# Kernel optimization log

Hardware: AMD Instinct MI355X
Metric: run time of the kernel (lower is better)

The kernel has to match this reference:

```python
"""Hybrid decoder trunk: DEPTH pre-RMSNorm residual layers, each = (parallel gated token-mixer block) + (conv-gated MLP), followed by a final RMSNorm.

Token-mixer block (Griffin-style parallel merge): h = RMSNorm(x); one combined input projection h @ w_in whose columns are partitioned into
  [gated-DeltaNet q|k|v (short-conv'd), decay logits, beta logits, output gate | Conformer GLU input | memory cross-attn queries | 3 branch gates].
  branch A: gated DeltaNet (causal short conv on q/k/v, L2-normed q/k, per-head decay, chunked delta rule, per-head gated RMSNorm) -> D_MODEL
  branch B: Conformer conv module (GLU -> causal depthwise conv w=31 -> LayerNorm -> swish -> pointwise) -> D_MODEL
  branch C: 4-head cross-attention into mem (B, 256, D_MODEL) -> D_MODEL
  merged = sum_i sigmoid(gate_i) * y_i (per channel), x += merged @ w_o.
Channel mixer: x += W_down(silu(causal_dwconv3(W_g h)) * W_v h), h = RMSNorm(x).

Inputs: x (BATCH, SEQ, D_MODEL), mem (BATCH, 256, D_MODEL), per-layer parameters stacked on a leading DEPTH axis.
Output: (BATCH, SEQ, D_MODEL).
"""
import math
import jax, jax.numpy as jnp
from jax import lax

D_MODEL = 1024
BATCH = 4
SEQ = 4096
DEPTH = 2

MEM_LEN = 256
EPS = 1e-6
GDN_HEADS = 4
GDN_DK = 128
GDN_DV = 128
GDN_CONV = 4
GDN_CHUNK = 64
QK_A = GDN_HEADS * GDN_DK
V_A = GDN_HEADS * GDN_DV
QKV_A = 2 * QK_A + V_A
CONV_CH = 512
CONV_K = 31
XA_HEADS = 4
XA_DH = 128
XA_W = XA_HEADS * XA_DH
N_BRANCH = 3
FFN_DIM = 2816
FFN_CONV = 3
IN_DIM = QKV_A + GDN_HEADS + GDN_HEADS + V_A + 2 * CONV_CH + XA_W + N_BRANCH * D_MODEL


def _split_points():
    p0 = QKV_A
    p1 = p0 + GDN_HEADS
    p2 = p1 + GDN_HEADS
    p3 = p2 + V_A
    p4 = p3 + 2 * CONV_CH
    p5 = p4 + XA_W
    return [p0, p1, p2, p3, p4, p5]


def rmsnorm(x, w):
    xf = x.astype(jnp.float32)
    y = xf * lax.rsqrt(jnp.mean(xf * xf, axis=-1, keepdims=True) + EPS)
    return (y * w.astype(jnp.float32)).astype(x.dtype)


def layernorm(x, w, b):
    xf = x.astype(jnp.float32)
    mu = jnp.mean(xf, axis=-1, keepdims=True)
    var = jnp.mean(jnp.square(xf - mu), axis=-1, keepdims=True)
    y = (xf - mu) * lax.rsqrt(var + EPS)
    return (y * w.astype(jnp.float32) + b.astype(jnp.float32)).astype(x.dtype)


def causal_dwconv(x, w):
    K, C = w.shape
    return lax.conv_general_dilated(
        x, w[:, None, :].astype(x.dtype), window_strides=(1,), padding=[(K - 1, 0)],
        dimension_numbers=('NWC', 'WIO', 'NWC'), feature_group_count=C)


def l2norm(x):
    xf = x.astype(jnp.float32)
    return xf * lax.rsqrt(jnp.sum(xf * xf, axis=-1, keepdims=True) + EPS)


def gated_delta_rule(q, k, v, g, beta):
    """Chunked gated delta rule. q,k: (B,S,H,dk) L2-normed; v: (B,S,H,dv);
    g: (B,S,H) per-step log decay (<= 0); beta: (B,S,H) in (0,1). Returns (B,S,H,dv) float32.
    S_t = exp(g_t) S_{t-1} (I - beta_t k_t k_t^T) + beta_t k_t v_t^T ; o_t = S_t^T q_t / sqrt(dk)."""
    Bn, Sn, H, dk = q.shape
    dv = v.shape[-1]
    C = GDN_CHUNK
    N = Sn // C
    f32 = jnp.float32

    def chunk(t):
        t = t.astype(f32).reshape((Bn, N, C, H) + t.shape[3:])
        return jnp.swapaxes(t, 2, 3)

    q = chunk(q) * (dk ** -0.5)
    k = chunk(k)
    v = chunk(v)
    beta = chunk(beta)
    g = jnp.cumsum(chunk(g), axis=-1)
    idx = jnp.arange(C)
    causal = idx[:, None] >= idx[None, :]
    strict = idx[:, None] > idx[None, :]
    decay = jnp.exp(jnp.where(causal, g[..., :, None] - g[..., None, :], -jnp.inf))
    kb = k * beta[..., None]
    A = jnp.where(strict, jnp.einsum('bnhid,bnhjd->bnhij', kb, k) * decay, 0.0)
    eye = jnp.eye(C, dtype=f32)
    T = lax.linalg.triangular_solve(eye + A, jnp.broadcast_to(eye, A.shape), left_side=True, lower=True)
    u = jnp.einsum('bnhij,bnhje->bnhie', T, v * beta[..., None])
    w = jnp.einsum('bnhij,bnhjd->bnhid', T, kb * jnp.exp(g)[..., None])
    qk = jnp.where(causal, jnp.einsum('bnhid,bnhjd->bnhij', q, k) * decay, 0.0)
    q_dec = q * jnp.exp(g)[..., None]
    g_last = g[..., -1]
    k_dec = k * jnp.exp(g_last[..., None] - g)[..., None]

    def step(state, inp):
        qd_c, kd_c, u_c, w_c, qk_c, gl_c = inp
        v_new = u_c - jnp.einsum('bhcd,bhde->bhce', w_c, state)
        o = jnp.einsum('bhcd,bhde->bhce', qd_c, state) + jnp.einsum('bhij,bhje->bhie', qk_c, v_new)
        state = state * jnp.exp(gl_c)[..., None, None] + jnp.einsum('bhcd,bhce->bhde', kd_c, v_new)
        return state, o

    xs = tuple(jnp.moveaxis(t, 1, 0) for t in (q_dec, k_dec, u, w, qk, g_last))
    s0 = jnp.zeros((Bn, H, dk, dv), f32)
    _, o = lax.scan(step, s0, xs)
    return jnp.transpose(o, (1, 0, 3, 2, 4)).reshape(Bn, Sn, H, dv)


def setup_inputs(seed: int = 0) -> dict:
    key = jax.random.key(seed)
    ks = jax.random.split(key, 32)
    f32 = jnp.float32
    L = DEPTH

    def nrm(k, shape, fan_in):
        return jax.random.normal(k, shape, f32) * (fan_in ** -0.5)

    def gain(k, shape):
        return 1.0 + 0.02 * jax.random.normal(k, shape, f32)

    def bias(k, shape):
        return 0.02 * jax.random.normal(k, shape, f32)

    dt = jnp.exp(jax.random.uniform(ks[5], (L, GDN_HEADS), f32, math.log(1e-3), math.log(1e-1)))
    return {
        'x': jax.random.normal(ks[0], (BATCH, SEQ, D_MODEL), f32),
        'mem': jax.random.normal(ks[1], (BATCH, MEM_LEN, D_MODEL), f32),
        'norm_mix': gain(ks[2], (L, D_MODEL)),
        'w_in': nrm(ks[3], (L, D_MODEL, IN_DIM), D_MODEL),
        'gdn_conv_w': nrm(ks[4], (L, GDN_CONV, QKV_A), GDN_CONV),
        'gdn_dt_bias': dt + jnp.log(-jnp.expm1(-dt)),
        'gdn_a_log': jnp.log(jax.random.uniform(ks[6], (L, GDN_HEADS), f32, 1.0, 16.0)),
        'gdn_norm': gain(ks[7], (L, GDN_DV)),
        'w_gdn_out': nrm(ks[8], (L, V_A, D_MODEL), V_A),
        'cc_glu_b': bias(ks[9], (L, 2 * CONV_CH)),
        'cc_dw_w': nrm(ks[10], (L, CONV_K, CONV_CH), CONV_K),
        'cc_dw_b': bias(ks[11], (L, CONV_CH)),
        'cc_ln_w': gain(ks[12], (L, CONV_CH)),
        'cc_ln_b': bias(ks[13], (L, CONV_CH)),
        'w_cc_out': nrm(ks[14], (L, CONV_CH, D_MODEL), CONV_CH),
        'mem_norm': gain(ks[15], (L, D_MODEL)),
        'w_mem_kv': nrm(ks[16], (L, D_MODEL, 2 * XA_W), D_MODEL),
        'w_xa_out': nrm(ks[17], (L, XA_W, D_MODEL), XA_W),
        'gate_b': bias(ks[18], (L, N_BRANCH * D_MODEL)),
        'w_o': nrm(ks[19], (L, D_MODEL, D_MODEL), D_MODEL),
        'norm_ffn': gain(ks[20], (L, D_MODEL)),
        'w_up': nrm(ks[21], (L, D_MODEL, 2 * FFN_DIM), D_MODEL),
        'ffn_dw_w': nrm(ks[22], (L, FFN_CONV, FFN_DIM), FFN_CONV),
        'ffn_dw_b': bias(ks[23], (L, FFN_DIM)),
        'w_down': nrm(ks[24], (L, FFN_DIM, D_MODEL), FFN_DIM),
        'norm_final': gain(ks[25], (D_MODEL,)),
    }


def reference(x, mem, norm_mix, w_in, gdn_conv_w, gdn_dt_bias, gdn_a_log, gdn_norm, w_gdn_out,
              cc_glu_b, cc_dw_w, cc_dw_b, cc_ln_w, cc_ln_b, w_cc_out,
              mem_norm, w_mem_kv, w_xa_out, gate_b, w_o,
              norm_ffn, w_up, ffn_dw_w, ffn_dw_b, w_down, norm_final):
    Bn, Sn, D = x.shape
    Mn = mem.shape[1]
    dt = x.dtype
    f32 = jnp.float32
    for l in range(DEPTH):
        h = rmsnorm(x, norm_mix[l])
        proj = h @ w_in[l]
        qkv_a, a_a, b_a, z_a, glu_in, q_c, gate_logits = jnp.split(proj, _split_points(), axis=-1)

        qkv_a = jax.nn.silu(causal_dwconv(qkv_a, gdn_conv_w[l]))
        q_a, k_a, v_a = jnp.split(qkv_a, [QK_A, 2 * QK_A], axis=-1)
        q_a = l2norm(q_a.reshape(Bn, Sn, GDN_HEADS, GDN_DK))
        k_a = l2norm(k_a.reshape(Bn, Sn, GDN_HEADS, GDN_DK))
        v_a = v_a.reshape(Bn, Sn, GDN_HEADS, GDN_DV)
        g_a = -jnp.exp(gdn_a_log[l].astype(f32)) * jax.nn.softplus(a_a.astype(f32) + gdn_dt_bias[l].astype(f32))
        beta_a = jax.nn.sigmoid(b_a.astype(f32))
        o_a = gated_delta_rule(q_a, k_a, v_a, g_a, beta_a).astype(dt)
        o_a = rmsnorm(o_a, gdn_norm[l]) * jax.nn.silu(z_a.reshape(Bn, Sn, GDN_HEADS, GDN_DV))
        y_a = o_a.reshape(Bn, Sn, V_A) @ w_gdn_out[l]

        glu = glu_in + cc_glu_b[l]
        u = glu[..., :CONV_CH] * jax.nn.sigmoid(glu[..., CONV_CH:])
        u = causal_dwconv(u, cc_dw_w[l]) + cc_dw_b[l]
        u = jax.nn.silu(layernorm(u, cc_ln_w[l], cc_ln_b[l]))
        y_b = u @ w_cc_out[l]

        kv_m = rmsnorm(mem, mem_norm[l]) @ w_mem_kv[l]
        k_m = kv_m[..., :XA_W].reshape(Bn, Mn, XA_HEADS, XA_DH)
        v_m = kv_m[..., XA_W:].reshape(Bn, Mn, XA_HEADS, XA_DH)
        q_m = q_c.reshape(Bn, Sn, XA_HEADS, XA_DH)
        s = jnp.einsum('bshd,bmhd->bhsm', q_m, k_m).astype(f32) * (XA_DH ** -0.5)
        p = jax.nn.softmax(s, axis=-1).astype(dt)
        o_c = jnp.einsum('bhsm,bmhd->bshd', p, v_m).reshape(Bn, Sn, XA_W)
        y_c = o_c @ w_xa_out[l]

        gates = jax.nn.sigmoid((gate_logits + gate_b[l]).astype(f32)).astype(dt).reshape(Bn, Sn, N_BRANCH, D)
        merged = gates[..., 0, :] * y_a + gates[..., 1, :] * y_b + gates[..., 2, :] * y_c
        x = x + merged @ w_o[l]

        h = rmsnorm(x, norm_ffn[l])
        up = h @ w_up[l]
        g_f = causal_dwconv(up[..., :FFN_DIM], ffn_dw_w[l]) + ffn_dw_b[l]
        x = x + (jax.nn.silu(g_f) * up[..., FFN_DIM:]) @ w_down[l]
    return rmsnorm(x, norm_final)
```

## Files before the change

### kernel.hip

```cpp
#include <hip/hip_runtime.h>
#include <cstdio>
#include <cstdint>

typedef unsigned short bf16;
#define DI __device__ __forceinline__

constexpr int D = 1024, BATCH = 4, SEQ = 4096, M = BATCH * SEQ, DEPTH = 2, MEM = 256;
constexpr int IN_DIM = 6664, FF = 2816;
constexpr float EPS = 1e-6f;

DI float bf2f(bf16 v) { return __uint_as_float(((unsigned)v) << 16); }
DI bf16 f2bf(float f) { unsigned u = __float_as_uint(f); u += 0x7fffu + ((u >> 16) & 1u); return (bf16)(u >> 16); }
DI float sigm(float x) { return 1.f / (1.f + expf(-x)); }
DI float silu(float x) { return x * sigm(x); }
DI float wave_sum(float v) {
#pragma unroll
    for (int o = 1; o < 64; o <<= 1) v += __shfl_xor(v, o);
    return v;
}

__global__ void __launch_bounds__(256) k_rowprep(const float* __restrict__ x, bf16* __restrict__ xb, float* __restrict__ rowss, int rows) {
    const int row = blockIdx.x * 4 + (threadIdx.x >> 6), lane = threadIdx.x & 63;
    if (row >= rows) return;
    const float4* xr = (const float4*)(x + (size_t)row * D);
// ... 717 lines not shown
struct SchedFFN {
    const char* xb; const char* wup; int G, c;
    DI bool next(int i, GUnit& u) const {
        const int T = i * G + c; if (T >= 67 * 22) return false;
        pg8::tile_order(T, 67, 22, u.pm, u.pn); u.hrowsA = 124; u.shrink = 1; u.aux = 0; u.type = 0; u.lda = D; u.ldb = D; u.nt = 16;
        u.A = xb + ((long)u.pm * 248 - 2) * D * 2; u.B = wup + (size_t)u.pn * 256 * D * 2; return true;
    }
};
struct EpiFFN {
    const float* rowss; const float* cw; const float* cb; bf16* act;
    DI void operator()(const f32x4 (&acc)[2][2][4][2], const GUnit& u, int wr, int wc, int fr, int fq, int lane, int wid) const {
        const int c0 = 128 * u.pn + wc * 32 + 8 * fq;
        float w0[8], w1[8], w2[8], bb[8];
#pragma unroll
        for (int h = 0; h < 2; ++h) { const f32x4 a = *(const f32x4*)(cw + c0 + 4 * h), b = *(const f32x4*)(cw + FF + c0 + 4 * h), c = *(const f32x4*)(cw + 2 * FF + c0 + 4 * h), d = *(const f32x4*)(cb + c0 + 4 * h);
#pragma unroll
            for (int j = 0; j < 4; ++j) { w0[4 * h + j] = a[j]; w1[4 * h + j] = b[j]; w2[4 * h + j] = c[j]; bb[4 * h + j] = d[j]; } }
        float rr8[2][4];
#pragma unroll
        for (int ai = 0; ai < 2; ++ai)
#pragma unroll
            for (int m = 0; m < 4; ++m) { const int row = 248 * u.pm + 124 * ai + 62 * wr - 2 + 16 * m + fr; const int rc = row < 0 ? 0 : (row >= M ? M - 1 : row); rr8[ai][m] = rowss[rc]; }
#pragma unroll
        for (int ai = 0; ai < 2; ++ai)
#pragma unroll
            for (int m = 0; m < 4; ++m) rr8[ai][m] = rsqrtf(rr8[ai][m] * (1.f / D) + EPS);
#pragma unroll
        for (int ai = 0; ai < 2; ++ai) {
            const int base = 248 * u.pm + 124 * ai + 62 * wr - 2;
            float pg[8];
#pragma unroll
            for (int m = 0; m < 4; ++m) {
                const int row = base + 16 * m + fr;
                const float r = rr8[ai][m];
                float g[8], p1[8], p2[8];
#pragma unroll
                for (int n = 0; n < 2; ++n)
#pragma unroll
                    for (int j = 0; j < 4; ++j) g[4 * n + j] = acc[ai][0][m][n][j] * r;
#pragma unroll
                for (int q = 0; q < 8; ++q) {
                    const float pq = m > 0 ? pg[q] : 0.f;
                    p1[q] = row_ror<1>(fr == 15 ? pq : g[q]); p2[q] = row_ror<2>(fr >= 14 ? pq : g[q]);
                }
                const int s = row & (SEQ - 1);
                const bool ok = (16 * m + fr >= 2) && row < M;
                float o[8];
#pragma unroll
                for (int q = 0; q < 8; ++q) {
                    float y = bb[q] + w2[q] * g[q];
                    y += (s >= 1) ? w1[q] * p1[q] : 0.f; y += (s >= 2) ? w0[q] * p2[q] : 0.f;
                    const float v = acc[ai][1][m][q >> 2][q & 3] * r;
                    o[q] = y * fsigm(y) * v;
                }
                if (ok) { u32x4 w; w.x = cvt_pk_bf16(o[0], o[1]); w.y = cvt_pk_bf16(o[2], o[3]); w.z = cvt_pk_bf16(o[4], o[5]); w.w = cvt_pk_bf16(o[6], o[7]);
                    *(u32x4*)(act + (size_t)row * FF + c0) = w; }
#pragma unroll
                for (int q = 0; q < 8; ++q) pg[q] = g[q];
            }
        }
    }
};
DI void phase_final(const MkArgs& a) {
    const int tid = hw_tid(), lane = tid & 63, wave = __builtin_amdgcn_readfirstlane(tid >> 6), bx = opq_s(blockIdx.x);
    const int gw = bx * NWAVES + wave, NGW = gridDim.x * NWAVES;
    const float* rowss = (const float*)(a.ws + WS_ROWSSA); const float* w = a.in[25];
    for (int row = gw; row < M; row += NGW) {
        float4* xr = (float4*)(a.out + (size_t)row * D); const float r = rsqrtf(rowss[row] * (1.f / D) + EPS);
#pragma unroll
        for (int j = 0; j < 4; ++j) { float4 v = xr[lane + 64 * j]; const float4 ww = ((const float4*)w)[lane + 64 * j];
            v.x *= r * ww.x; v.y *= r * ww.y; v.z *= r * ww.z; v.w *= r * ww.w; xr[lane + 64 * j] = v; }
    }
}
DI void zero_f32(float* p, int n) { for (int i = opq_s(blockIdx.x) * NTHR + hw_tid(); i < n; i += gridDim.x * NTHR) p[i] = 0.f; }

constexpr int GDNI_UNIT = 73728 + 256, GO_EGL = 73728, GO_W = 0, GO_Q = 16384, GO_K = 32768, GO_QK = 49152, GO_U = 57344;
constexpr size_t WS_EGL = 1 * MiB + 128 * 1024;
DI LAS bf16* opq_l16(LAS bf16* p) { asm volatile("" : "+v"(p)); return p; }
DI LAS float* opq_l(LAS float* p) { asm volatile("" : "+v"(p)); return p; }
DI int img128(int row, int k) { const int p = permk(k); return row * 256 + (((p >> 3) ^ (row & 15)) << 4) + ((p & 7) << 1); }
DI int img64(int row, int k) { const int p = permk(k); return row * 128 + (((p >> 3) ^ ((row >> 1) & 7)) << 4) + ((p & 7) << 1); }
DI int uidx(int c, int e) { const int ii = c & 31, hh = (ii >> 2) & 1, reg = (ii & 3) + 4 * (ii >> 3); return (((e >> 5) * 2 + (c >> 5)) * 64 + (e & 31) + 32 * hh) * 16 + reg; }

DI void gdn_prep_unit(const MkArgs& a, LAS unsigned char* lds, int u, int tid_in) {
    const int tid = opq_v(tid_in);
    const int l = a.layer, lane = tid & 63, wave = tid >> 6;
    const int bh = u >> 6, n = u & 63, b = bh >> 2, h = bh & 3, t0 = b * SEQ + n * 64, s0 = n * 64;
    unsigned char* ws = a.ws; unsigned char* gu = ws + WS_GDNI + (size_t)u * GDNI_UNIT;
    constexpr int LD = 132;
    LAS float* qf = (LAS float*)lds; LAS float* kf = qf + 64 * LD; LAS float* vf = kf + 64 * LD; LAS float* Am = vf + 64 * LD; LAS float* Qm = Am + 4096; LAS float* gcs = Qm + 4096; LAS float* bet = gcs + 64;
    __syncthreads();
    if (tid < 384) {
        const int c8 = tid % 48, rb = tid / 48, g = c8 >> 4, cc = (c8 & 15) * 8, i0 = rb * 8;
        const bf16* P = (const bf16*)(ws + WS_PQ + (size_t)g * (16 * MiB)) + h * 128 + cc;
        u32x4 raw[11];
#pragma unroll
        for (int j = 0; j < 11; ++j) { const int row = i0 - 3 + j; raw[j] = (u32x4){0u, 0u, 0u, 0u}; if (s0 + row >= 0) raw[j] = *(const u32x4*)(P + (size_t)(t0 + row) * 512); }
        const float* cw = a.in[4] + l * 4 * 1536 + g * 512 + h * 128 + cc;
        f32x4 w[4][2];
#pragma unroll
        for (int j = 0; j < 4; ++j) { w[j][0] = *(const f32x4*)(cw + j * 1536); w[j][1] = *(const f32x4*)(cw + j * 1536 + 4); }
        LAS float* dst = qf + g * 64 * LD + i0 * LD + cc;
#pragma unroll
        for (int r = 0; r < 8; ++r) { f32x4 y0 = {0.f, 0.f, 0.f, 0.f}, y1 = {0.f, 0.f, 0.f, 0.f};
#pragma unroll
            for (int j = 0; j < 4; ++j) { const u32x4 x = raw[r + j];
                const f32x4 x0 = {__uint_as_float(x.x << 16), __uint_as_float(x.x & 0xffff0000u), __uint_as_float(x.y << 16), __uint_as_float(x.y & 0xffff0000u)};
                const f32x4 x1 = {__uint_as_float(x.z << 16), __uint_as_float(x.z & 0xffff0000u), __uint_as_float(x.w << 16), __uint_as_float(x.w & 0xffff0000u)};
                y0 += w[j][0] * x0; y1 += w[j][1] * x1; }
#pragma unroll
            for (int e = 0; e < 4; ++e) { y0[e] = y0[e] * fsigm(y0[e]); y1[e] = y1[e] * fsigm(y1[e]); }
            *(LAS f32x4*)(dst + r * LD) = y0; *(LAS f32x4*)(dst + r * LD + 4) = y1; }
    }
    else if (wave == 6) {
        float v = ((const float*)(ws + WS_GDEC))[(size_t)(t0 + lane) * 4 + h];
#pragma unroll
        for (int o = 1; o < 64; o <<= 1) { const float t = __int_as_float(__builtin_amdgcn_ds_bpermute(((lane - o) & 63) << 2, __float_as_int(v))); if (lane >= o) v += t; }
        gcs[lane] = v; bet[lane] = ((const float*)(ws + WS_BETA))[(size_t)(t0 + lane) * 4 + h];
        if (lane == 63) __hip_atomic_store((float*)(gu + GO_EGL), __expf(v), __ATOMIC_RELAXED, __HIP_MEMORY_SCOPE_AGENT);
    }
    __syncthreads();
    {
        const int rv = tid >> 2, qd = tid & 3; LAS float* row = (rv < 64 ? qf : kf) + (rv & 63) * LD + 4 * qd;
        f32x4 x[8]; float ss = 0.f;
#pragma unroll
        for (int k = 0; k < 8; ++k) { x[k] = *(const LAS f32x4*)(row + 16 * k); ss += (x[k][0] * x[k][0] + x[k][1] * x[k][1]) + (x[k][2] * x[k][2] + x[k][3] * x[k][3]); }
        ss += shx<1>(ss, lane); ss += shx<2>(ss, lane);
        const float sc = rsqrtf(ss + EPS);
#pragma unroll
        for (int k = 0; k < 8; ++k) *(LAS f32x4*)(row + 16 * k) = x[k] * sc;
    }
    __syncthreads();
    {
        const int i = tid >> 3, jq = tid & 7;
        float ak[8], aq[8];
#pragma unroll
        for (int jj = 0; jj < 8; ++jj) { ak[jj] = 0.f; aq[jj] = 0.f; }
        for (int d = 0; d < 128; d += 4) { const f32x4 ki = *(const LAS f32x4*)(kf + i * LD + d), qi = *(const LAS f32x4*)(qf + i * LD + d);
#pragma unroll
            for (int jj = 0; jj < 8; ++jj) { const f32x4 kj = *(const LAS f32x4*)(kf + (8 * jj + jq) * LD + d);
                ak[jj] += ki[0] * kj[0] + ki[1] * kj[1] + ki[2] * kj[2] + ki[3] * kj[3]; aq[jj] += qi[0] * kj[0] + qi[1] * kj[1] + qi[2] * kj[2] + qi[3] * kj[3]; } }
        const float gi = gcs[i], bi = bet[i];
#pragma unroll
        for (int jj = 0; jj < 8; ++jj) { const int j = 8 * jj + jq; const float dec = __expf(fminf(gi - gcs[j], 0.f));
            Am[i * 64 + j] = i > j ? bi * ak[jj] * dec : 0.f; Qm[i * 64 + j] = i >= j ? aq[jj] * 0.08838834764831845f * dec : 0.f; }
    }
    __syncthreads();
    float X[64];
    const int col = tid & 127; const bool isw = (tid & 128) != 0;
    if (tid < 256) {
        LAS float* src = opq_l((isw ? kf : vf) + col); LAS float* gb = opq_l(gcs);
#pragma unroll
        for (int i = 0; i < 64; ++i) { const float bi = gb[64 + i]; X[i] = src[i * LD] * bi * (isw ? __expf(gb[i]) : 1.f); }
    }
    __syncthreads();
    if (tid < 256) {
        LAS float* Ab = opq_l(Am);
#pragma unroll
        for (int I = 0; I < 4; ++I) {
#pragma unroll
            for (int j = 0; j < 16 * I; j += 4) {
                f32x4 av[16];
#pragma unroll
                for (int ii = 0; ii < 16; ++ii) av[ii] = *(const LAS f32x4*)(Ab + (16 * I + ii) * 64 + j);
                asm volatile("" ::: "memory");
#pragma unroll
                for (int ii = 0; ii < 16; ++ii) { const int i = 16 * I + ii; X[i] -= av[ii][0] * X[j]; X[i] -= av[ii][1] * X[j + 1]; X[i] -= av[ii][2] * X[j + 2]; X[i] -= av[ii][3] * X[j + 3]; }
            }
#pragma unroll
            for (int rg = 0; rg < 4; ++rg) {
                f32x4 dv[4][4];
#pragma unroll
                for (int r4 = 0; r4 < 4; ++r4)
#pragma unroll
                    for (int q = 0; q < 4; ++q) if (4 * q < 4 * rg + r4) dv[r4][q] = *(const LAS f32x4*)(Ab + (16 * I + 4 * rg + r4) * 64 + 16 * I + 4 * q);
                asm volatile("" ::: "memory");
#pragma unroll
                for (int r4 = 0; r4 < 4; ++r4) { const int ii = 4 * rg + r4, i = 16 * I + ii; float acc = X[i];
#pragma unroll
                    for (int jj = 0; jj < ii; ++jj) acc -= dv[r4][jj >> 2][jj & 3] * X[16 * I + jj];
                    X[i] = acc; }
            }
        }
        LAS unsigned char* stg = (LAS unsigned char*)vf;
        if (isw) {
#pragma unroll
            for (int i = 0; i < 64; ++i) *(LAS bf16*)(stg + img128(i, col)) = f2bf(-X[i]);
        } else {
#pragma unroll
            for (int i = 0; i < 64; ++i) ((LAS bf16*)(stg + 16384))[uidx(i, col)] = f2bf(X[i]);
        }
    } else {
        const int t2 = tid - 256;
        for (int it = t2; it < 64 * 32; it += 256) { const int c = it >> 5, d = (it & 31) * 4; const float sc = 0.08838834764831845f * __expf(gcs[c]);
            const f32x4 q = *(const LAS f32x4*)(qf + c * LD + d);
            u32x2 w; w.x = cvt_pk_bf16(q[0] * sc, q[1] * sc); w.y = cvt_pk_bf16(q[2] * sc, q[3] * sc); st8_wt(gu + GO_Q + img128(c, d), w); }
        const float gl = gcs[63];
        for (int it = t2; it < 128 * 16; it += 256) { const int d = it >> 4, c = (it & 15) * 4;
            float v[4];
#pragma unroll
            for (int j = 0; j < 4; ++j) v[j] = kf[(c + j) * LD + d] * __expf(fminf(gl - gcs[c + j], 0.f));
            u32x2 w; w.x = cvt_pk_bf16(v[0], v[1]); w.y = cvt_pk_bf16(v[2], v[3]); st8_wt(gu + GO_K + img64(d, c), w); }
        for (int it = t2; it < 64 * 16; it += 256) { const int c = it >> 4, c2 = (it & 15) * 4; const f32x4 q = *(const LAS f32x4*)(Qm + c * 64 + c2);
            u32x2 w; w.x = cvt_pk_bf16(q[0], q[1]); w.y = cvt_pk_bf16(q[2], q[3]); st8_wt(gu + GO_QK + img64(c, c2), w); }
    }
    __syncthreads();
    {
        const LAS unsigned char* stg = (const LAS unsigned char*)vf;
        const __amdgpu_buffer_rsrc_t rs = __builtin_amdgcn_make_buffer_rsrc(gu, 0, GDNI_UNIT, 0x00020000);
#pragma unroll
        for (int k = 0; k < 4; ++k) { const int o = (k * NTHR + tid) * 16; const u32x4 v = *(const LAS u32x4*)(stg + o); st16_wt(rs, (unsigned)(o < 16384 ? GO_W + o : GO_U + o - 16384), v); }
    }
    asm volatile("s_waitcnt vmcnt(0)" ::: "memory");
    __syncthreads();
    if (tid == 0) {
        __hip_atomic_store((unsigned*)(ws + WS_FLAG) + u * 16, (unsigned)(l + 1), __ATOMIC_RELAXED, __HIP_MEMORY_SCOPE_AGENT); }
}
DI void gdn_scan_simple(const MkArgs& a, LAS unsigned char* lds, int bh, int tid) {
    const int l = a.layer, b = bh >> 2, h = bh & 3, e = tid & 127, dh = (tid >> 7) & 1; const bool act = tid < 256;
    unsigned char* ws = a.ws;
    LAS float* vnl = opq_l((LAS float*)lds + e); LAS float* pvl = opq_l((LAS float*)lds + 64 * 128 + e); LAS float* pvd = opq_l((LAS float*)lds + 64 * 128 + dh * 64 * 128 + e);
    float S[64];
#pragma unroll
    for (int d = 0; d < 64; ++d) S[d] = 0.f;
    for (int n = 0; n < 64; ++n) {
        const int u = bh * 64 + n; const unsigned char* gu = ws + WS_GDNI + (size_t)u * GDNI_UNIT; const float egl = ((const float*)(ws + WS_EGL))[u];
        if (act) {
            for (int c = 0; c < 64; ++c) { float acc = 0.f;
#pragma unroll
                for (int d = 0; d < 64; d += 4) { const ushort4 w = *(const ushort4*)(gu + GO_W + img128(c, 64 * dh + d)); acc += bf2f(w.x) * S[d] + bf2f(w.y) * S[d + 1] + bf2f(w.z) * S[d + 2] + bf2f(w.w) * S[d + 3]; if ((d & 12) == 12) asm volatile("" ::: "memory"); }
                pvd[c * 128] = acc; }
        }
        __syncthreads();
        if (act) for (int c = 32 * dh; c < 32 * dh + 32; ++c) vnl[c * 128] = bf2f(((const bf16*)(gu + GO_U))[uidx(c, e)]) + pvl[c * 128] + pvl[(64 + c) * 128];
        __syncthreads();
        if (act) {
            for (int c = 0; c < 64; ++c) { float acc = 0.f;
#pragma unroll
                for (int d = 0; d < 64; d += 4) { const ushort4 w = *(const ushort4*)(gu + GO_Q + img128(c, 64 * dh + d)); acc += bf2f(w.x) * S[d] + bf2f(w.y) * S[d + 1] + bf2f(w.z) * S[d + 2] + bf2f(w.w) * S[d + 3]; if ((d & 12) == 12) asm volatile("" ::: "memory"); }
                for (int c2 = 32 * dh; c2 < 32 * dh + 32; c2 += 4) { const ushort4 w = *(const ushort4*)(gu + GO_QK + img64(c, c2));
                    acc += bf2f(w.x) * vnl[c2 * 128] + bf2f(w.y) * vnl[(c2 + 1) * 128] + bf2f(w.z) * vnl[(c2 + 2) * 128] + bf2f(w.w) * vnl[(c2 + 3) * 128]; }
                pvd[c * 128] = acc; }
#pragma unroll
            for (int d = 0; d < 64; ++d) { float acc = S[d] * egl;
                for (int c = 0; c < 64; c += 4) { const ushort4 w = *(const ushort4*)(gu + GO_K + img64(64 * dh + d, c));
                    acc += bf2f(w.x) * vnl[c * 128] + bf2f(w.y) * vnl[(c + 1) * 128] + bf2f(w.z) * vnl[(c + 2) * 128] + bf2f(w.w) * vnl[(c + 3) * 128]; }
                S[d] = acc; asm volatile("" ::: "memory"); }
        }
        __syncthreads();
        {
            const int c = tid >> 3, e0 = (tid & 7) * 16; const size_t t = (size_t)b * SEQ + n * 64 + c;
            float o[16], ss = 0.f;
            LAS float* pr = opq_l((LAS float*)lds + 64 * 128 + c * 128 + e0);
#pragma unroll
            for (int j = 0; j < 16; ++j) { o[j] = pr[j] + pr[64 * 128 + j]; ss += o[j] * o[j]; }
            ss += shx<1>(ss, 0); ss += shx<2>(ss, 0); ss += shx<4>(ss, 0);
            const float rr = rsqrtf(ss * (1.f / 128.f) + EPS); const float* gw = a.in[7] + l * 128 + e0;
            const bf16* zp = (const bf16*)(ws + WS_PZ) + t * 512 + h * 128 + e0; bf16* op = (bf16*)(ws + WS_OA) + t * 512 + h * 128 + e0;
#pragma unroll
            for (int j = 0; j < 16; ++j) { const float z = bf2f(zp[j]); op[j] = f2bf(o[j] * rr * gw[j] * (z * fsigm(z))); }
        }
        __syncthreads();
    }
}

typedef float f32x16 __attribute__((ext_vector_type(16)));
DI bf16x8 pack8(const f32x16& x, const int s) { u32x4 p; p.x = cvt_pk_bf16(x[8 * s], x[8 * s + 1]); p.y = cvt_pk_bf16(x[8 * s + 2], x[8 * s + 3]); p.z = cvt_pk_bf16(x[8 * s + 4], x[8 * s + 5]); p.w = cvt_pk_bf16(x[8 * s + 6], x[8 * s + 7]); return __builtin_bit_cast(bf16x8, p); }
#define MFMA32(a_, b_, c_) __builtin_amdgcn_mfma_f32_32x32x16_bf16((a_), (b_), (c_), 0, 0, 0)
#define BAR_L() do { asm volatile("s_waitcnt lgkmcnt(0)" ::: "memory"); __builtin_amdgcn_s_barrier(); asm volatile("" ::: "memory"); } while (0)
#define BAR_ALL() do { asm volatile("s_waitcnt vmcnt(0) lgkmcnt(0)" ::: "memory"); __builtin_amdgcn_s_barrier(); asm volatile("" ::: "memory"); } while (0)
DI void gdn_scan_mfma(const MkArgs& a, LAS unsigned char* lds, int bh, int tid) {
    const int l = a.layer, lane = tid & 63, wave = __builtin_amdgcn_readfirstlane(tid >> 6), b = bh >> 2, h = bh & 3;
    unsigned char* ws = a.ws; const unsigned char* g0 = ws + WS_GDNI + (size_t)bh * 64 * GDNI_UNIT;
    constexpr int OPB = 57344, OB_OFF = 2 * OPB;
    LAS float* OB = (LAS float*)(lds + OB_OFF);
    if (wave < 4) {
        const int r = lane & 31, hh = lane >> 5, sl = wave;
        f32x16 S0, S1, S2, S3;
#pragma unroll
        for (int i = 0; i < 16; ++i) { S0[i] = 0.f; S1[i] = 0.f; S2[i] = 0.f; S3[i] = 0.f; }
        const int rb128 = r * 256, sw128 = r & 15, rb64 = r * 128, sw64 = (r >> 1) & 7;
        BAR_L();
        const unsigned char* up = g0 + GO_U + (size_t)((sl * 2) * 64 + lane) * 32;
        u32x4 una[2][2], unb[2][2];
#pragma unroll
        for (int rt = 0; rt < 2; ++rt) { una[rt][0] = *(const u32x4*)(up + rt * 2048); una[rt][1] = *(const u32x4*)(up + rt * 2048 + 16);
            unb[rt][0] = *(const u32x4*)(up + GDNI_UNIT + rt * 2048); unb[rt][1] = *(const u32x4*)(up + GDNI_UNIT + rt * 2048 + 16); }
        float ega = *(const float*)(g0 + GO_EGL), egb = *(const float*)(g0 + GDNI_UNIT + GO_EGL);
        BAR_L();
#pragma unroll 1
        for (int n = 0; n < 64; n += 2) {
            {
            LAS unsigned char* op = lds + ((n) & 1) * OPB;
            const float egl = ega;
            f32x16 v0, v1;
#pragma unroll
            for (int q = 0; q < 4; ++q) { const unsigned w0 = q < 2 ? (q == 0 ? una[0][0].x : una[0][0].y) : (q == 2 ? una[0][0].z : una[0][0].w);
                v0[2 * q] = __uint_as_float(w0 << 16); v0[2 * q + 1] = __uint_as_float(w0 & 0xffff0000u);
                const unsigned w1 = q < 2 ? (q == 0 ? una[0][1].x : una[0][1].y) : (q == 2 ? una[0][1].z : una[0][1].w);
                v0[8 + 2 * q] = __uint_as_float(w1 << 16); v0[8 + 2 * q + 1] = __uint_as_float(w1 & 0xffff0000u);
                const unsigned w2 = q < 2 ? (q == 0 ? una[1][0].x : una[1][0].y) : (q == 2 ? una[1][0].z : una[1][0].w);
                v1[2 * q] = __uint_as_float(w2 << 16); v1[2 * q + 1] = __uint_as_float(w2 & 0xffff0000u);
                const unsigned w3 = q < 2 ? (q == 0 ? una[1][1].x : una[1][1].y) : (q == 2 ? una[1][1].z : una[1][1].w);
                v1[8 + 2 * q] = __uint_as_float(w3 << 16); v1[8 + 2 * q + 1] = __uint_as_float(w3 & 0xffff0000u); }
            if ((n) + 2 < 64) { const unsigned char* upn = up + (size_t)((n) + 2) * GDNI_UNIT; ega = *(const float*)(g0 + (size_t)((n) + 2) * GDNI_UNIT + GO_EGL);
#pragma unroll
                for (int rt = 0; rt < 2; ++rt) { una[rt][0] = *(const u32x4*)(upn + rt * 2048); una[rt][1] = *(const u32x4*)(upn + rt * 2048 + 16); } }
            bf16x8 sb[8];
            sb[0] = pack8(S0, 0); sb[1] = pack8(S0, 1); sb[2] = pack8(S1, 0); sb[3] = pack8(S1, 1); sb[4] = pack8(S2, 0); sb[5] = pack8(S2, 1); sb[6] = pack8(S3, 0); sb[7] = pack8(S3, 1);
            f32x16 o0, o1;
#pragma unroll
            for (int i = 0; i < 16; ++i) { o0[i] = 0.f; o1[i] = 0.f; }
            bf16x8 fa[2][4];
#define LD_A(dst, kk_) do { const int co_ = ((2 * (kk_) + hh) ^ sw128) << 4; dst[0] = *(const LAS bf16x8*)(op + GO_W + rb128 + co_); dst[1] = *(const LAS bf16x8*)(op + GO_W + 32 * 256 + rb128 + co_); \
                dst[2] = *(const LAS bf16x8*)(op + GO_Q + rb128 + co_); dst[3] = *(const LAS bf16x8*)(op + GO_Q + 32 * 256 + rb128 + co_); } while (0)
            LD_A(fa[0], 0);
#pragma unroll
            for (int kk = 0; kk < 8; ++kk) {
                if (kk < 7) LD_A(fa[(kk + 1) & 1], kk + 1);
                v0 = MFMA32(fa[kk & 1][0], sb[kk], v0); v1 = MFMA32(fa[kk & 1][1], sb[kk], v1); o0 = MFMA32(fa[kk & 1][2], sb[kk], o0); o1 = MFMA32(fa[kk & 1][3], sb[kk], o1); }
#undef LD_A
            __builtin_amdgcn_sched_group_barrier(0x100, 4, 0);
#pragma unroll
            for (int kk = 0; kk < 7; ++kk) { __builtin_amdgcn_sched_group_barrier(0x100, 4, 0); __builtin_amdgcn_sched_group_barrier(0x008, 4, 0); }
            __builtin_amdgcn_sched_group_barrier(0x008, 4, 0);
            bf16x8 fc[2][6];
#define LD_B(dst, kk_) do { const int co_ = ((2 * (kk_) + hh) ^ sw64) << 4; dst[0] = *(const LAS bf16x8*)(op + GO_QK + rb64 + co_); dst[1] = *(const LAS bf16x8*)(op + GO_QK + 32 * 128 + rb64 + co_); \
                dst[2] = *(const LAS bf16x8*)(op + GO_K + rb64 + co_); dst[3] = *(const LAS bf16x8*)(op + GO_K + 32 * 128 + rb64 + co_); \
                dst[4] = *(const LAS bf16x8*)(op + GO_K + 64 * 128 + rb64 + co_); dst[5] = *(const LAS bf16x8*)(op + GO_K + 96 * 128 + rb64 + co_); } while (0)
            LD_B(fc[0], 0);
            S0 = S0 * egl; S1 = S1 * egl; S2 = S2 * egl; S3 = S3 * egl;
            bf16x8 vb[4];
            vb[0] = pack8(v0, 0); vb[1] = pack8(v0, 1); vb[2] = pack8(v1, 0); vb[3] = pack8(v1, 1);
#pragma unroll
            for (int kk = 0; kk < 4; ++kk) {
                if (kk < 3) LD_B(fc[(kk + 1) & 1], kk + 1);
                o0 = MFMA32(fc[kk & 1][0], vb[kk], o0); o1 = MFMA32(fc[kk & 1][1], vb[kk], o1);
                S0 = MFMA32(fc[kk & 1][2], vb[kk], S0); S1 = MFMA32(fc[kk & 1][3], vb[kk], S1); S2 = MFMA32(fc[kk & 1][4], vb[kk], S2); S3 = MFMA32(fc[kk & 1][5], vb[kk], S3); }
#undef LD_B
            __builtin_amdgcn_sched_group_barrier(0x100, 6, 0);
#pragma unroll
            for (int kk = 0; kk < 3; ++kk) { __builtin_amdgcn_sched_group_barrier(0x100, 6, 0); __builtin_amdgcn_sched_group_barrier(0x008, 6, 0); }
            __builtin_amdgcn_sched_group_barrier(0x008, 6, 0);
            BAR_L();
#pragma unroll
            for (int i = 0; i < 16; ++i) { const int c = (i & 3) + 8 * (i >> 2) + 4 * hh;
                OB[c * 128 + 32 * sl + r] = o0[i]; OB[(32 + c) * 128 + 32 * sl + r] = o1[i]; }
            BAR_L();
            }
            {
            LAS unsigned char* op = lds + ((n + 1) & 1) * OPB;
            const float egl = egb;
            f32x16 v0, v1;
#pragma unroll
            for (int q = 0; q < 4; ++q) { const unsigned w0 = q < 2 ? (q == 0 ? unb[0][0].x : unb[0][0].y) : (q == 2 ? unb[0][0].z : unb[0][0].w);
                v0[2 * q] = __uint_as_float(w0 << 16); v0[2 * q + 1] = __uint_as_float(w0 & 0xffff0000u);
                const unsigned w1 = q < 2 ? (q == 0 ? unb[0][1].x : unb[0][1].y) : (q == 2 ? unb[0][1].z : unb[0][1].w);
                v0[8 + 2 * q] = __uint_as_float(w1 << 16); v0[8 + 2 * q + 1] = __uint_as_float(w1 & 0xffff0000u);
                const unsigned w2 = q < 2 ? (q == 0 ? unb[1][0].x : unb[1][0].y) : (q == 2 ? unb[1][0].z : unb[1][0].w);
                v1[2 * q] = __uint_as_float(w2 << 16); v1[2 * q + 1] = __uint_as_float(w2 & 0xffff0000u);
                const unsigned w3 = q < 2 ? (q == 0 ? unb[1][1].x : unb[1][1].y) : (q == 2 ? unb[1][1].z : unb[1][1].w);
                v1[8 + 2 * q] = __uint_as_float(w3 << 16); v1[8 + 2 * q + 1] = __uint_as_float(w3 & 0xffff0000u); }
            if ((n + 1) + 2 < 64) { const unsigned char* upn = up + (size_t)((n + 1) + 2) * GDNI_UNIT; egb = *(const float*)(g0 + (size_t)((n + 1) + 2) * GDNI_UNIT + GO_EGL);
#pragma unroll
                for (int rt = 0; rt < 2; ++rt) { unb[rt][0] = *(const u32x4*)(upn + rt * 2048); unb[rt][1] = *(const u32x4*)(upn + rt * 2048 + 16); } }
            bf16x8 sb[8];
            sb[0] = pack8(S0, 0); sb[1] = pack8(S0, 1); sb[2] = pack8(S1, 0); sb[3] = pack8(S1, 1); sb[4] = pack8(S2, 0); sb[5] = pack8(S2, 1); sb[6] = pack8(S3, 0); sb[7] = pack8(S3, 1);
            f32x16 o0, o1;
#pragma unroll
            for (int i = 0; i < 16; ++i) { o0[i] = 0.f; o1[i] = 0.f; }
            bf16x8 fa[2][4];
#define LD_A(dst, kk_) do { const int co_ = ((2 * (kk_) + hh) ^ sw128) << 4; dst[0] = *(const LAS bf16x8*)(op + GO_W + rb128 + co_); dst[1] = *(const LAS bf16x8*)(op + GO_W + 32 * 256 + rb128 + co_); \
                dst[2] = *(const LAS bf16x8*)(op + GO_Q + rb128 + co_); dst[3] = *(const LAS bf16x8*)(op + GO_Q + 32 * 256 + rb128 + co_); } while (0)
            LD_A(fa[0], 0);
#pragma unroll
            for (int kk = 0; kk < 8; ++kk) {
                if (kk < 7) LD_A(fa[(kk + 1) & 1], kk + 1);
                v0 = MFMA32(fa[kk & 1][0], sb[kk], v0); v1 = MFMA32(fa[kk & 1][1], sb[kk], v1); o0 = MFMA32(fa[kk & 1][2], sb[kk], o0); o1 = MFMA32(fa[kk & 1][3], sb[kk], o1); }
#undef LD_A
            __builtin_amdgcn_sched_group_barrier(0x100, 4, 0);
#pragma unroll
            for (int kk = 0; kk < 7; ++kk) { __builtin_amdgcn_sched_group_barrier(0x100, 4, 0); __builtin_amdgcn_sched_group_barrier(0x008, 4, 0); }
            __builtin_amdgcn_sched_group_barrier(0x008, 4, 0);
            bf16x8 fc[2][6];
#define LD_B(dst, kk_) do { const int co_ = ((2 * (kk_) + hh) ^ sw64) << 4; dst[0] = *(const LAS bf16x8*)(op + GO_QK + rb64 + co_); dst[1] = *(const LAS bf16x8*)(op + GO_QK + 32 * 128 + rb64 + co_); \
                dst[2] = *(const LAS bf16x8*)(op + GO_K + rb64 + co_); dst[3] = *(const LAS bf16x8*)(op + GO_K + 32 * 128 + rb64 + co_); \
                dst[4] = *(const LAS bf16x8*)(op + GO_K + 64 * 128 + rb64 + co_); dst[5] = *(const LAS bf16x8*)(op + GO_K + 96 * 128 + rb64 + co_); } while (0)
            LD_B(fc[0], 0);
            S0 = S0 * egl; S1 = S1 * egl; S2 = S2 * egl; S3 = S3 * egl;
            bf16x8 vb[4];
            vb[0] = pack8(v0, 0); vb[1] = pack8(v0, 1); vb[2] = pack8(v1, 0); vb[3] = pack8(v1, 1);
#pragma unroll
            for (int kk = 0; kk < 4; ++kk) {
                if (kk < 3) LD_B(fc[(kk + 1) & 1], kk + 1);
                o0 = MFMA32(fc[kk & 1][0], vb[kk], o0); o1 = MFMA32(fc[kk & 1][1], vb[kk], o1);
                S0 = MFMA32(fc[kk & 1][2], vb[kk], S0); S1 = MFMA32(fc[kk & 1][3], vb[kk], S1); S2 = MFMA32(fc[kk & 1][4], vb[kk], S2); S3 = MFMA32(fc[kk & 1][5], vb[kk], S3); }
#undef LD_B
            __builtin_amdgcn_sched_group_barrier(0x100, 6, 0);
#pragma unroll
            for (int kk = 0; kk < 3; ++kk) { __builtin_amdgcn_sched_group_barrier(0x100, 6, 0); __builtin_amdgcn_sched_group_barrier(0x008, 6, 0); }
            __builtin_amdgcn_sched_group_barrier(0x008, 6, 0);
            BAR_L();
#pragma unroll
            for (int i = 0; i < 16; ++i) { const int c = (i & 3) + 8 * (i >> 2) + 4 * hh;
                OB[c * 128 + 32 * sl + r] = o0[i]; OB[(32 + c) * 128 + 32 * sl + r] = o1[i]; }
            BAR_L();
            }
        }
    } else if (wave < 6) {
        const int hw = wave - 4;
#define SCAN_DMA(n_) do { const unsigned char* src_ = g0 + (size_t)(n_) * GDNI_UNIT + lane * 16; LAS unsigned char* dst_ = lds + ((n_) & 1) * OPB; \
            _Pragma("unroll") for (int k_ = 0; k_ < 28; ++k_) __builtin_amdgcn_global_load_lds((const unsigned*)(src_ + (k_ * 2 + hw) * 1024), (LAS unsigned*)(dst_ + (k_ * 2 + hw) * 1024), 16, 0, 0); } while (0)
#define SCAN_POLL(n_) do { if (hw == 0 && (n_) < 64) { const unsigned* fl_ = (const unsigned*)(ws + WS_FLAG) + (bh * 64 + (n_)) * 16; unsigned sp_ = 0; \
                while ((unsigned)__builtin_amdgcn_readfirstlane(__hip_atomic_load(fl_, __ATOMIC_RELAXED, __HIP_MEMORY_SCOPE_AGENT)) < (unsigned)(l + 1)) { __builtin_amdgcn_s_sleep(2); if (++sp_ > (1u << 22)) break; } } } while (0)
#define SCAN_FENCE() do { if (hw == 0) { __builtin_amdgcn_fence(__ATOMIC_ACQUIRE, "agent"); asm volatile("s_waitcnt vmcnt(0)" ::: "memory"); } } while (0)
        SCAN_POLL(0); SCAN_POLL(1); SCAN_POLL(2); SCAN_POLL(3); SCAN_POLL(4); SCAN_POLL(5); SCAN_FENCE();
        BAR_ALL();
        SCAN_DMA(0);
        BAR_ALL();
#pragma unroll 1
        for (int n = 0; n < 64; ++n) {
            if (n + 1 < 64) SCAN_DMA(n + 1);
            if ((n & 3) == 0) { SCAN_POLL(n + 6); SCAN_POLL(n + 7); SCAN_POLL(n + 8); SCAN_POLL(n + 9); SCAN_FENCE(); }
            __builtin_amdgcn_s_barrier();
            BAR_ALL();
        }
#undef SCAN_DMA
#undef SCAN_POLL
#undef SCAN_FENCE
    } else {
        const int t3 = tid - 384, c = t3 >> 1, e0 = (t3 & 1) * 64;
        const bf16* zbase = (const bf16*)(ws + WS_PZ) + ((size_t)b * SEQ + c) * 512 + h * 128 + e0; bf16* obase = (bf16*)(ws + WS_OA) + ((size_t)b * SEQ + c) * 512 + h * 128 + e0;
        f32x4 gwr[16];
#pragma unroll
        for (int j = 0; j < 16; ++j) gwr[j] = *(const f32x4*)(a.in[7] + l * 128 + e0 + 4 * j);
        u32x4 za[8], zb[8];
#define SCAN_ZLD(dst, n_) do { _Pragma("unroll") for (int j_ = 0; j_ < 8; ++j_) dst[j_] = *(const u32x4*)(zbase + (size_t)(n_) * 64 * 512 + 8 * j_); } while (0)
#define SCAN_OUT(zr, n_) do { const LAS float* orow = OB + c * 128 + e0; float ss_ = 0.f; \
            _Pragma("unroll") for (int j_ = 0; j_ < 16; ++j_) { const f32x4 ov_ = *(const LAS f32x4*)(orow + 4 * j_); ss_ += (ov_[0] * ov_[0] + ov_[1] * ov_[1]) + (ov_[2] * ov_[2] + ov_[3] * ov_[3]); } \
            ss_ += shx<1>(ss_, lane); const float rr_ = rsqrtf(ss_ * (1.f / 128.f) + EPS); bf16* op_ = obase + (size_t)(n_) * 64 * 512; \
            _Pragma("unroll") for (int j_ = 0; j_ < 8; ++j_) { const u32x4 zz = zr[j_]; const f32x4 g0_ = gwr[2 * j_], g1_ = gwr[2 * j_ + 1]; \
                const f32x4 oa_ = *(const LAS f32x4*)(orow + 8 * j_), ob_ = *(const LAS f32x4*)(orow + 8 * j_ + 4); \
                float z_[8] = {__uint_as_float(zz.x << 16), __uint_as_float(zz.x & 0xffff0000u), __uint_as_float(zz.y << 16), __uint_as_float(zz.y & 0xffff0000u), __uint_as_float(zz.z << 16), __uint_as_float(zz.z & 0xffff0000u), __uint_as_float(zz.w << 16), __uint_as_float(zz.w & 0xffff0000u)}; \
                float y_[8]; _Pragma("unroll") for (int q_ = 0; q_ < 8; ++q_) y_[q_] = (q_ < 4 ? oa_[q_] * g0_[q_] : ob_[q_ - 4] * g1_[q_ - 4]) * rr_ * (z_[q_] * fsigm(z_[q_])); \
                u32x4 w_; w_.x = cvt_pk_bf16(y_[0], y_[1]); w_.y = cvt_pk_bf16(y_[2], y_[3]); w_.z = cvt_pk_bf16(y_[4], y_[5]); w_.w = cvt_pk_bf16(y_[6], y_[7]); *(u32x4*)(op_ + 8 * j_) = w_; } } while (0)
        BAR_L();
        SCAN_ZLD(za, 0);
        BAR_L();
#pragma unroll 1
        for (int n = 0; n < 64; n += 2) {
            if (n >= 2) SCAN_OUT(zb, n - 1);
            SCAN_ZLD(zb, n + 1);
            BAR_L(); BAR_L();
            SCAN_OUT(za, n);
            if (n + 2 < 64) SCAN_ZLD(za, n + 2);
            BAR_L(); BAR_L();
        }
        SCAN_OUT(zb, 63);
#undef SCAN_OUT
#undef SCAN_ZLD
    }
}

DI void xattn_unit(const MkArgs& a, LAS unsigned char* lds, int u, int tid) {
    const int lane = tid & 63, wave = __builtin_amdgcn_readfirstlane(tid >> 6), r = lane & 31, hh = lane >> 5;
    const int qb = u & 15, bhd = u >> 4, head = bhd & 3, b = bhd >> 2;
    unsigned char* ws = a.ws;
    __syncthreads();
    { const unsigned char* ksrc = ws + WS_KVM + (size_t)bhd * 65536 + lane * 16; const unsigned char* vsrc = ksrc + MiB;
#pragma unroll
      for (int k = 0; k < 8; ++k) { __builtin_amdgcn_global_load_lds((const unsigned*)(ksrc + (k * 8 + wave) * 1024), (LAS unsigned*)(lds + (k * 8 + wave) * 1024), 16, 0, 0);
                                    __builtin_amdgcn_global_load_lds((const unsigned*)(vsrc + (k * 8 + wave) * 1024), (LAS unsigned*)(lds + 65536 + (k * 8 + wave) * 1024), 16, 0, 0); } }
    const size_t row = (size_t)b * SEQ + qb * 256 + wave * 32 + r;
    bf16* qrow = (bf16*)(ws + WS_QC) + row * 512 + head * 128;
    bf16x8 qf[8];
#pragma unroll
    for (int ks = 0; ks < 8; ++ks) qf[ks] = *(const bf16x8*)(qrow + 16 * ks + 8 * hh);
    BAR_ALL();
    float mx = -3.0e38f;
#pragma unroll 1
    for (int hf = 0; hf < 2; ++hf) {
        f32x16 sc[4];
#pragma unroll
        for (int kt = 0; kt < 4; ++kt) {
#pragma unroll
            for (int i = 0; i < 16; ++i) sc[kt][i] = 0.f;
#pragma unroll
            for (int ks = 0; ks < 8; ++ks) { const bf16x8 kf = *(const LAS bf16x8*)(lds + (32 * (4 * hf + kt) + r) * 256 + (((2 * ks + hh) ^ (r & 15)) << 4)); sc[kt] = MFMA32(kf, qf[ks], sc[kt]); } }
#pragma unroll
        for (int kt = 0; kt < 4; ++kt)
#pragma unroll
            for (int i = 0; i < 16; ++i) mx = fmaxf(mx, sc[kt][i]);
    }
    mx = fmaxf(mx, shx<32>(mx, lane));
    const float c2 = 0.08838834764831845f * 1.4426950408889634f; float sum = 0.f;
    f32x16 o[4];
#pragma unroll
    for (int t = 0; t < 4; ++t)
#pragma unroll
        for (int i = 0; i < 16; ++i) o[t][i] = 0.f;
#pragma unroll 1
    for (int hf = 0; hf < 2; ++hf) {
        f32x16 sc[4];
#pragma unroll
        for (int kt = 0; kt < 4; ++kt) {
#pragma unroll
// ... 338 lines not shown
```

Measured before the change: 1.928 ms.

## Compute GDN chunk K·K^T and Q·K^T with split-bf16 MFMA, poll flags per chunk

```diff
diff --git a/kernel.hip b/kernel.hip
--- a/kernel.hip
+++ b/kernel.hip
@@ -823,6 +823,8 @@
 DI int img64(int row, int k) { const int p = permk(k); return row * 128 + (((p >> 3) ^ ((row >> 1) & 7)) << 4) + ((p & 7) << 1); }
 DI int uidx(int c, int e) { const int ii = c & 31, hh = (ii >> 2) & 1, reg = (ii & 3) + 4 * (ii >> 3); return (((e >> 5) * 2 + (c >> 5)) * 64 + (e & 31) + 32 * hh) * 16 + reg; }
 
+typedef float f32x16 __attribute__((ext_vector_type(16)));
+#define MFMA32(a_, b_, c_) __builtin_amdgcn_mfma_f32_32x32x16_bf16((a_), (b_), (c_), 0, 0, 0)
 DI void gdn_prep_unit(const MkArgs& a, LAS unsigned char* lds, int u, int tid_in) {
     const int tid = opq_v(tid_in);
     const int l = a.layer, lane = tid & 63, wave = tid >> 6;
@@ -873,18 +875,31 @@
     }
     __syncthreads();
     {
-        const int i = tid >> 3, jq = tid & 7;
-        float ak[8], aq[8];
-#pragma unroll
-        for (int jj = 0; jj < 8; ++jj) { ak[jj] = 0.f; aq[jj] = 0.f; }
-        for (int d = 0; d < 128; d += 4) { const f32x4 ki = *(const LAS f32x4*)(kf + i * LD + d), qi = *(const LAS f32x4*)(qf + i * LD + d);
-#pragma unroll
-            for (int jj = 0; jj < 8; ++jj) { const f32x4 kj = *(const LAS f32x4*)(kf + (8 * jj + jq) * LD + d);
-                ak[jj] += ki[0] * kj[0] + ki[1] * kj[1] + ki[2] * kj[2] + ki[3] * kj[3]; aq[jj] += qi[0] * kj[0] + qi[1] * kj[1] + qi[2] * kj[2] + qi[3] * kj[3]; } }
-        const float gi = gcs[i], bi = bet[i];
-#pragma unroll
-        for (int jj = 0; jj < 8; ++jj) { const int j = 8 * jj + jq; const float dec = __expf(fminf(gi - gcs[j], 0.f));
-            Am[i * 64 + j] = i > j ? bi * ak[jj] * dec : 0.f; Qm[i * 64 + j] = i >= j ? aq[jj] * 0.08838834764831845f * dec : 0.f; }
+        const int mat = wave >> 2, ti = (wave >> 1) & 1, tj = wave & 1, r = lane & 31, kg = lane >> 5;
+        f32x16 acc;
+#pragma unroll
+        for (int e = 0; e < 16; ++e) acc[e] = 0.f;
+        if (tj <= ti) {
+            const LAS float* ap = (mat ? qf : kf) + (32 * ti + r) * LD + 8 * kg; const LAS float* bp = kf + (32 * tj + r) * LD + 8 * kg;
+#pragma unroll
+            for (int ks = 0; ks < 8; ++ks) {
+                const f32x4 a0 = *(const LAS f32x4*)(ap + 16 * ks), a1 = *(const LAS f32x4*)(ap + 16 * ks + 4), b0 = *(const LAS f32x4*)(bp + 16 * ks), b1 = *(const LAS f32x4*)(bp + 16 * ks + 4);
+                u32x4 ah, al, bh, bl;
+#define SPLIT2(x0_, x1_, hi_, lo_) do { hi_ = cvt_pk_bf16((x0_), (x1_)); lo_ = cvt_pk_bf16((x0_) - __uint_as_float(hi_ << 16), (x1_) - __uint_as_float(hi_ & 0xffff0000u)); } while (0)
+                SPLIT2(a0[0], a0[1], ah.x, al.x); SPLIT2(a0[2], a0[3], ah.y, al.y); SPLIT2(a1[0], a1[1], ah.z, al.z); SPLIT2(a1[2], a1[3], ah.w, al.w);
+                SPLIT2(b0[0], b0[1], bh.x, bl.x); SPLIT2(b0[2], b0[3], bh.y, bl.y); SPLIT2(b1[0], b1[1], bh.z, bl.z); SPLIT2(b1[2], b1[3], bh.w, bl.w);
+#undef SPLIT2
+                acc = MFMA32(__builtin_bit_cast(bf16x8, ah), __builtin_bit_cast(bf16x8, bh), acc);
+                acc = MFMA32(__builtin_bit_cast(bf16x8, ah), __builtin_bit_cast(bf16x8, bl), acc);
+                acc = MFMA32(__builtin_bit_cast(bf16x8, al), __builtin_bit_cast(bf16x8, bh), acc);
+            }
+        }
+        const int j = 32 * tj + r; const float gj = gcs[j];
+        LAS float* dstm = mat ? Qm : Am;
+#pragma unroll
+        for (int e = 0; e < 16; ++e) { const int i = 32 * ti + (e & 3) + 8 * (e >> 2) + 4 * kg; const float dec = __expf(fminf(gcs[i] - gj, 0.f));
+            const float v = mat ? (i >= j ? acc[e] * 0.08838834764831845f * dec : 0.f) : (i > j ? bet[i] * acc[e] * dec : 0.f);
+            dstm[i * 64 + j] = v; }
     }
     __syncthreads();
     float X[64];
@@ -1005,9 +1020,7 @@
     }
 }
 
-typedef float f32x16 __attribute__((ext_vector_type(16)));
 DI bf16x8 pack8(const f32x16& x, const int s) { u32x4 p; p.x = cvt_pk_bf16(x[8 * s], x[8 * s + 1]); p.y = cvt_pk_bf16(x[8 * s + 2], x[8 * s + 3]); p.z = cvt_pk_bf16(x[8 * s + 4], x[8 * s + 5]); p.w = cvt_pk_bf16(x[8 * s + 6], x[8 * s + 7]); return __builtin_bit_cast(bf16x8, p); }
-#define MFMA32(a_, b_, c_) __builtin_amdgcn_mfma_f32_32x32x16_bf16((a_), (b_), (c_), 0, 0, 0)
 #define BAR_L() do { asm volatile("s_waitcnt lgkmcnt(0)" ::: "memory"); __builtin_amdgcn_s_barrier(); asm volatile("" ::: "memory"); } while (0)
 #define BAR_ALL() do { asm volatile("s_waitcnt vmcnt(0) lgkmcnt(0)" ::: "memory"); __builtin_amdgcn_s_barrier(); asm volatile("" ::: "memory"); } while (0)
 DI void gdn_scan_mfma(const MkArgs& a, LAS unsigned char* lds, int bh, int tid) {
@@ -1162,7 +1175,7 @@
 #pragma unroll 1
         for (int n = 0; n < 64; ++n) {
             if (n + 1 < 64) SCAN_DMA(n + 1);
-            if ((n & 3) == 0) { SCAN_POLL(n + 6); SCAN_POLL(n + 7); SCAN_POLL(n + 8); SCAN_POLL(n + 9); SCAN_FENCE(); }
+            { SCAN_POLL(n + 6); SCAN_FENCE(); }
             __builtin_amdgcn_s_barrier();
             BAR_ALL();
         }
```

After: 1.885 ms. 2.2% less time.
